# Performance work log

Measured on AMD Instinct MI355X. Metric: run time of the kernel, lower is better.

The kernel has to match this reference:

```python
import math
import jax, jax.numpy as jnp
from jax import lax

D_MODEL = 1024
BATCH = 16
SEQ = 2048
DEPTH = 4

GRID_W = 64
CTX_LEN = 256
N_MIXERS = 3
N_MOD = 9
D_FF = 2816
MACARON_W = 0.5
NORM_EPS = 1e-6
NEG_INF = -1e9

DA_HEADS = 8
DA_HEAD_DIM = 64
DA_Q_BLOCK = 128
ROPE_BASE = 10000.0
ROPE_PAIRS = DA_HEAD_DIM // 4

NA_HEADS = 16
NA_HEAD_DIM = D_MODEL // NA_HEADS
NA_ROWS = 8
NA_COLS = 16

RW_HEAD = 64
RW_HEADS = D_MODEL // RW_HEAD
RW_DECAY_LORA = 64
RW_AAA_LORA = 64
RW_GATE_LORA = 160
RW_LN_EPS = 64e-5


def _rmsnorm(h, g):
    hf = h.astype(jnp.float32)
    hf = hf * lax.rsqrt(jnp.mean(hf * hf, axis=-1, keepdims=True) + NORM_EPS)
    return hf.astype(h.dtype) * g


def _modulate(h, shift, scale):
    return h * (1 + scale) + shift


def _ffn_sublayer(h, mod, g_pre, g_post, w_in, w_out):
    shift, scale, gate = mod
    u = _modulate(_rmsnorm(h, g_pre), shift, scale)
    a, b = jnp.split(u @ w_in, 2, axis=-1)
    y = (jax.nn.silu(a) * b) @ w_out
    return h + MACARON_W * gate * _rmsnorm(y, g_post)


def _axial_rope_tables(seq_len):
    t = jnp.arange(seq_len)
    pos = jnp.stack([t // GRID_W, t % GRID_W], axis=-1).astype(jnp.float32)
    freq = ROPE_BASE ** (-jnp.arange(ROPE_PAIRS, dtype=jnp.float32) / ROPE_PAIRS)
    ang = pos[:, :, None] * freq
    return jnp.cos(ang), jnp.sin(ang)


def _axial_rope(x, cos, sin):
    d = x.shape[-1]
    xr = x.reshape(x.shape[:-1] + (2, 2, d // 4))
    x1, x2 = xr[..., 0, :], xr[..., 1, :]
    bshape = (cos.shape[0],) + (1,) * (x.ndim - 3) + (2, d // 4)
    c = cos.reshape(bshape).astype(x.dtype)
    s = sin.reshape(bshape).astype(x.dtype)
    return jnp.stack([x1 * c - x2 * s, x2 * c + x1 * s], axis=-2).reshape(x.shape)


def _attend(q, k, v):
    s = jnp.einsum('bthd,bkhd->bhtk', q, k).astype(jnp.float32)
    p = jax.nn.softmax(s, axis=-1).astype(v.dtype)
    return jnp.einsum('bhtk,bkhd->bthd', p, v)


def _diff_attend(q, k, v, lam):
    s = jnp.einsum('bthjd,bkhjd->bhjtk', q, k).astype(jnp.float32)
    p = jax.nn.softmax(s, axis=-1)
    p = p[:, :, 0] - lam.astype(jnp.float32) * p[:, :, 1]
    return jnp.einsum('bhtk,bkhe->bthe', p.astype(v.dtype), v)


def _diff_attention(uc, ux, w_in, w_out, lam_vec, subln_g, lam_init, cos, sin, need_ctx):
    B, S, D = ux.shape
    H, d = DA_HEADS, DA_HEAD_DIM

    def proj(u):
        L = u.shape[1]
        q, k, v = jnp.split(u @ w_in, 3, axis=-1)
        return (q.reshape(B, L, H, 2, d) * d ** -0.5, k.reshape(B, L, H, 2, d), v.reshape(B, L, H, 2 * d))

    qc, kc, vc = proj(uc)
    qx, kx, vx = proj(ux)
    qx = _axial_rope(qx, cos, sin)
    kx = _axial_rope(kx, cos, sin)
    lam = (jnp.exp(jnp.sum(lam_vec[0] * lam_vec[1])) - jnp.exp(jnp.sum(lam_vec[2] * lam_vec[3]))
           + lam_init)
    k_all = jnp.concatenate([kc, kx], axis=1)
    v_all = jnp.concatenate([vc, vx], axis=1)
    nb = S // DA_Q_BLOCK
    qb = jnp.moveaxis(qx.reshape(B, nb, DA_Q_BLOCK, H, 2, d), 1, 0)
    ox = lax.map(lambda q: _diff_attend(q, k_all, v_all, lam), qb)
    ox = jnp.moveaxis(ox, 0, 1).reshape(B, S, H, 2 * d)

    def out(o):
        o = _rmsnorm(o, subln_g) * (1 - lam_init)
        return o.reshape(o.shape[0], o.shape[1], H * 2 * d) @ w_out

    yx = out(ox)
    yc = out(_diff_attend(qc, kc, vc, lam)) if need_ctx else None
    return yc, yx


def _neighbourhood_attention(uc, ux, w_in, w_out, rpb, need_ctx):
    B, S, D = ux.shape
    C = uc.shape[1]
    H, d = NA_HEADS, NA_HEAD_DIM
    rows = S // GRID_W
    kr = min(NA_ROWS, rows)

    def proj(u):
        L = u.shape[1]
        q, k, v = jnp.split(u @ w_in, 3, axis=-1)
        return q.reshape(B, L, H, d) * d ** -0.5, k.reshape(B, L, H, d), v.reshape(B, L, H, d)

    qc, kc, vc = proj(uc)
    qx, kx, vx = proj(ux)
    q_grid = qx.reshape(B, rows, GRID_W, H, d)
    k_grid = kx.reshape(B, rows, GRID_W, H, d)
    v_grid = vx.reshape(B, rows, GRID_W, H, d)
    col = jnp.arange(GRID_W)
    col_start = jnp.clip(col - NA_COLS // 2, 0, GRID_W - NA_COLS)
    col_in = (col[None, :] >= col_start[:, None]) & (col[None, :] < col_start[:, None] + NA_COLS)
    col_off = jnp.clip(col[None, :] - col[:, None] + NA_COLS - 1, 0, 2 * NA_COLS - 2)
    col_bias = jnp.where(col_in, rpb[:, :, col_off].astype(jnp.float32), NEG_INF)

    def row_block(r):
        rs = jnp.clip(r - kr // 2, 0, rows - kr)
        q = lax.dynamic_index_in_dim(q_grid, r, axis=1, keepdims=False)
        kb = lax.dynamic_slice_in_dim(k_grid, rs, kr, axis=1)
        vb = lax.dynamic_slice_in_dim(v_grid, rs, kr, axis=1)
        bias = jnp.swapaxes(col_bias[:, rs + jnp.arange(kr) - r + NA_ROWS - 1], 1, 2)
        s_lat = jnp.einsum('bqhd,brkhd->bhqrk', q, kb).astype(jnp.float32) + bias
        s_ctx = jnp.einsum('bqhd,bchd->bhqc', q, kc).astype(jnp.float32)
        s = jnp.concatenate([s_ctx, s_lat.reshape(B, H, GRID_W, kr * GRID_W)], axis=-1)
        p = jax.nn.softmax(s, axis=-1).astype(vx.dtype)
        p_ctx = p[..., :C]
        p_lat = p[..., C:].reshape(B, H, GRID_W, kr, GRID_W)
        return (jnp.einsum('bhqc,bchd->bqhd', p_ctx, vc)
                + jnp.einsum('bhqrk,brkhd->bqhd', p_lat, vb))

    ox = lax.map(row_block, jnp.arange(rows))
    yx = jnp.moveaxis(ox, 0, 1).reshape(B, S, D) @ w_out
    yc = _attend(qc, kc, vc).reshape(B, C, D) @ w_out if need_ctx else None
    return yc, yx


def _rwkv7_prep(u, mu, w_in, w0, w1, w2, a0, a1, a2, g1, g2, k_k, k_a):
    B, L, D = u.shape
    H, N = RW_HEADS, RW_HEAD
    f32 = jnp.float32
    zero = jnp.zeros_like(u[:, :1])
    xx = 0.5 * (jnp.concatenate([zero, u[:, :-1]], axis=1) + jnp.concatenate([u[:, 1:], zero], axis=1)) - u
    xr, xw, xk, xv, xa, xg = [u + xx * mu[j] for j in range(6)]
    w_r, w_k, w_v = jnp.split(w_in, 3, axis=1)
    r = xr @ w_r
    k = xk @ w_k
    v = xv @ w_v
    lora_w = jnp.einsum('zblr,zrd->zbld', jnp.tanh(jnp.einsum('bld,zdr->zblr', xw, w1)), w2)
    w_log = -jax.nn.softplus(-(w0[:, None, None, :] + lora_w).astype(f32)) - 0.5
    decay = jnp.exp(-jnp.exp(w_log))
    a = jax.nn.sigmoid(a0[:, None, None, :]
                       + jnp.einsum('zblr,zrd->zbld', jnp.einsum('bld,zdr->zblr', xa, a1), a2))
    g = jax.nn.sigmoid(xg @ g1) @ g2
    kk = (k * k_k).reshape(B, L, H, N).astype(f32)
    kk = kk / jnp.maximum(jnp.linalg.norm(kk, axis=-1, keepdims=True), 1e-12)
    kd = k[None] * (1 + (a - 1) * k_a)

    def heads(t):
        return t.reshape(t.shape[:-1] + (H, N)).astype(f32)

    def two(t):
        return jnp.broadcast_to(t, (2,) + t.shape)

    def orient(t):
        t = jnp.stack([t[0], jnp.flip(t[1], axis=1)])
        return jnp.moveaxis(t, 2, 0)

    scan_in = (orient(two(heads(r))), orient(heads(decay)), orient(heads(kd)),
               orient(two(heads(v))), orient(two(-kk)), orient(kk[None] * heads(a)))
    return scan_in, (r, kd, v, g)


def _wkv7_scan(state0, r, w, k, v, a, b):
    def step(S, inp):
        rt, wt, kt, vt, at, bt = inp
        sa = jnp.einsum('zbhvk,zbhk->zbhv', S, at)
        S = S * wt[..., None, :] + sa[..., :, None] * bt[..., None, :] + vt[..., :, None] * kt[..., None, :]
        return S, jnp.einsum('zbhvk,zbhk->zbhv', S, rt)
    return lax.scan(step, state0, (r, w, k, v, a, b))


def _rwkv7_readout(y, r, kd, v, g, r_k, ln_g, ln_b, w_out):
    B, L, D = r.shape
    H, N = RW_HEADS, RW_HEAD
    y = jnp.moveaxis(y, 0, 2)
    y = y[0] + jnp.flip(y[1], axis=1)
    mean = jnp.mean(y, axis=-1, keepdims=True)
    var = jnp.mean(jnp.square(y - mean), axis=-1, keepdims=True)
    y = ((y - mean) * lax.rsqrt(var + RW_LN_EPS)).reshape(B, L, D).astype(r.dtype) * ln_g + ln_b
    rh = r.reshape(B, L, H, N)
    kh = (kd[0] + kd[1]).reshape(B, L, H, N)
    bonus = jnp.sum(rh * kh * r_k, axis=-1, keepdims=True) * v.reshape(B, L, H, N)
    return ((y + bonus.reshape(B, L, D)) * g) @ w_out


def _rwkv7_mixer(uc, ux, mu, w_in, w_out, w0, w1, w2, a0, a1, a2, g1, g2, k_k, k_a, r_k,
                 ln_g, ln_b, need_ctx):
    B = ux.shape[0]
    in_c, aux_c = _rwkv7_prep(uc, mu, w_in, w0, w1, w2, a0, a1, a2, g1, g2, k_k, k_a)
    in_x, aux_x = _rwkv7_prep(ux, mu, w_in, w0, w1, w2, a0, a1, a2, g1, g2, k_k, k_a)
    s0 = jnp.zeros((2, B, RW_HEADS, RW_HEAD, RW_HEAD), jnp.float32)
    s_ctx, y_c = _wkv7_scan(s0, *in_c)
    _, y_x = _wkv7_scan(s_ctx, *in_x)
    yx = _rwkv7_readout(y_x, *aux_x, r_k, ln_g, ln_b, w_out)
    yc = _rwkv7_readout(y_c, *aux_c, r_k, ln_g, ln_b, w_out) if need_ctx else None
    return yc, yx


def setup_inputs(seed: int = 0) -> dict:
    key = jax.random.key(seed)
    ks = iter(jax.random.split(key, 48))
    f32 = jnp.float32
    D, F = D_MODEL, D_FF
    n_a, n_b, n_c = [len(range(m, DEPTH, N_MIXERS)) for m in range(N_MIXERS)]

    def nrm(shape, scale):
        return jax.random.normal(next(ks), shape, f32) * scale

    def gain(shape):
        return 1.0 + nrm(shape, 0.05)

    return {
        'x': nrm((BATCH, SEQ, D), 1.0),
        'c': nrm((BATCH, D), 1.0),
        'ctx': nrm((BATCH, CTX_LEN, D), 1.0),
        'c_ctx': nrm((D,), 1.0),
        'ada_w': nrm((DEPTH, D, N_MOD * D), 0.5 * D ** -0.5),
        'ada_b': nrm((DEPTH, N_MOD * D), 0.02),
        'norm_g': gain((DEPTH, 6, D)),
        'ffn_w_in': nrm((DEPTH, 2, D, 2 * F), D ** -0.5),
        'ffn_w_out': nrm((DEPTH, 2, F, D), F ** -0.5),
        'da_w_in': nrm((n_a, D, 3 * D), D ** -0.5),
        'da_w_out': nrm((n_a, D, D), D ** -0.5),
        'da_lambda': nrm((n_a, 4, DA_HEAD_DIM), 0.1),
        'da_subln_g': gain((n_a, 2 * DA_HEAD_DIM)),
        'na_w_in': nrm((n_b, D, 3 * D), D ** -0.5),
        'na_w_out': nrm((n_b, D, D), D ** -0.5),
        'na_rpb': nrm((n_b, NA_HEADS, 2 * NA_ROWS - 1, 2 * NA_COLS - 1), 0.2),
        'rw_mu': jax.random.uniform(next(ks), (n_c, 6, D), f32),
        'rw_w_in': nrm((n_c, D, 3 * D), D ** -0.5),
        'rw_w_out': nrm((n_c, D, D), D ** -0.5),
        'rw_w0': jax.random.uniform(next(ks), (n_c, 2, D), f32, -6.0, -1.0),
        'rw_w1': nrm((n_c, 2, D, RW_DECAY_LORA), D ** -0.5),
        'rw_w2': nrm((n_c, 2, RW_DECAY_LORA, D), 0.1 * RW_DECAY_LORA ** -0.5),
# ... rest of the reference not shown
```

## Files before the change

kernel.hip:

```cpp
#include <hip/hip_runtime.h>
#include <hip/hip_cooperative_groups.h>
#include <cstdio>
#include <cstdint>
namespace cg = cooperative_groups;
#ifndef REP_MASK
#define REP_MASK 0
#endif

#define LAS __attribute__((address_space(3)))
#define DI __device__ __forceinline__
typedef unsigned short bf16_t;
typedef short bf16x8 __attribute__((ext_vector_type(8)));
typedef short s16x4 __attribute__((ext_vector_type(4)));
typedef float f32x2 __attribute__((ext_vector_type(2)));
typedef float f32x4 __attribute__((ext_vector_type(4)));
typedef float f32x16 __attribute__((ext_vector_type(16)));
typedef unsigned u32x4 __attribute__((ext_vector_type(4)));
typedef unsigned u32x2 __attribute__((ext_vector_type(2)));
typedef __bf16 bf2_t __attribute__((ext_vector_type(2)));

constexpr int DM = 1024, NB = 16, SEQ = 2048, CTX = 256, LROW = 2304, MROWS = NB * LROW, FF = 2816, NMOD = 9216;
constexpr float NORM_EPS = 1e-6f;
constexpr float LOG2E = 1.4426950408889634f;
constexpr float QSCALE = 0.125f * LOG2E;
// ... 330 lines not shown
    }
    __syncthreads();
    convert_layer(F, ws, 0);
}

struct RowPass {
    const float* hsrc_lat; const float* hsrc_ctx; float* hdst_lat; float* hdst_ctx;
    const bf16_t* Y;
    const float* gpost; int gate_idx; float coef; int lpost;
    const float* gpre; int shift_idx; int lpre;
    bf16_t* U; int ldu; int skip_ctx;
};
DI void row_pass(Frame& F, unsigned char* ws, const RowPass& P, int row_lo, int row_hi, int widx, int nw) {
    const float* MOD = (const float*)(ws + WS_MOD);
    const int rpw = (row_hi - row_lo + nw - 1) / nw;
    const int rbeg = row_lo + widx * rpw, rend = min(rbeg + rpw, row_hi);
    if (rbeg >= rend) return;
    const int l4 = 4 * F.lane;
    f32x4 gpo[4], gpr[4], gat[4], shf[4], scl[4];
#pragma unroll
    for (int j = 0; j < 4; ++j) { gpo[j] = *(const f32x4*)(P.gpost + l4 + 256 * j); gpr[j] = P.gpre ? *(const f32x4*)(P.gpre + l4 + 256 * j) : (f32x4){0.f, 0.f, 0.f, 0.f}; }
    int cur_mrow = -1;
    f32x4 hn[4]; u32x2 yn[4];
#define RP_ADDR(row, isctx, hoff) const int _b = (row) / LROW, _t = (row) % LROW; const bool isctx = _t < CTX; \
        const size_t hoff = isctx ? ((size_t)_b * CTX + _t) * DM : ((size_t)_b * SEQ + (_t - CTX)) * DM;
#define RP_LOAD(row) do { RP_ADDR(row, ic_, ho_) if (!(ic_ && P.skip_ctx)) { const float* hs_ = (ic_ ? P.hsrc_ctx : P.hsrc_lat) + ho_ + l4; \
        _Pragma("unroll") for (int j = 0; j < 4; ++j) hn[j] = *(const f32x4*)(hs_ + 256 * j); \
        if (P.Y) { const bf16_t* yr_ = P.Y + (size_t)(row) * DM + l4; _Pragma("unroll") for (int j = 0; j < 4; ++j) yn[j] = *(const u32x2*)(yr_ + 256 * j); } } } while (0)
    RP_LOAD(rbeg);
    for (int row = rbeg; row < rend; ++row) {
        f32x4 h[4]; u32x2 yv[4];
#pragma unroll
        for (int j = 0; j < 4; ++j) { h[j] = hn[j]; yv[j] = yn[j]; }
        if (row + 1 < rend) RP_LOAD(row + 1);
        RP_ADDR(row, isctx, hoff)
        if (isctx && P.skip_ctx) continue;
        float* hd = (isctx ? P.hdst_ctx : P.hdst_lat) + hoff + l4;
        const bool copy_h = ((isctx ? P.hsrc_ctx : P.hsrc_lat) != (isctx ? P.hdst_ctx : P.hdst_lat));
        const int mrow = isctx ? 16 : _b;
        if (mrow != cur_mrow) { cur_mrow = mrow;
            const float* gate = MOD + ((size_t)P.lpost * 17 + mrow) * NMOD + P.gate_idx * DM + l4;
            const float* sh = MOD + ((size_t)P.lpre * 17 + mrow) * NMOD + P.shift_idx * DM + l4;
#pragma unroll
            for (int j = 0; j < 4; ++j) { gat[j] = *(const f32x4*)(gate + 256 * j) * P.coef; shf[j] = *(const f32x4*)(sh + 256 * j); scl[j] = *(const f32x4*)(sh + DM + 256 * j) + 1.f; } }
        if (P.Y) {
            f32x4 y[4]; float ss = 0.f;
#pragma unroll
            for (int j = 0; j < 4; ++j) { y[j] = (f32x4){bflo(yv[j].x), bfhi(yv[j].x), bflo(yv[j].y), bfhi(yv[j].y)};
                ss += (y[j].x * y[j].x + y[j].y * y[j].y) + (y[j].z * y[j].z + y[j].w * y[j].w); }
            const float rstd = 1.f / sqrtf(wave_sum(ss) * (1.f / DM) + NORM_EPS);
#pragma unroll
            for (int j = 0; j < 4; ++j) h[j] = h[j] + gat[j] * ((y[j] * rstd) * gpo[j]);
        }
        if (P.Y || copy_h) {
#pragma unroll
            for (int j = 0; j < 4; ++j) *(f32x4*)(hd + 256 * j) = h[j];
        }
        if (P.gpre) {
            float ss = 0.f;
#pragma unroll
            for (int j = 0; j < 4; ++j) ss += (h[j].x * h[j].x + h[j].y * h[j].y) + (h[j].z * h[j].z + h[j].w * h[j].w);
            const float rstd = 1.f / sqrtf(wave_sum(ss) * (1.f / DM) + NORM_EPS);
            bf16_t* ur = P.U + (size_t)row * P.ldu + l4;
#pragma unroll
            for (int j = 0; j < 4; ++j) { const f32x4 u = ((h[j] * rstd) * gpr[j]) * scl[j] + shf[j];
                *(u32x2*)(ur + 256 * j) = (u32x2){pk2(u.x, u.y), pk2(u.z, u.w)}; }
        }
    }
#undef RP_ADDR
#undef RP_LOAD
}

DI void xx_pass(Frame& F, unsigned char* ws) {
    bf16_t* U = (bf16_t*)(ws + WS_U);
    u32x4 nc[2], np[2], nn[2];
#define XX_LOAD(row_) do { const int t_ = (row_) % LROW; const bool fi_ = (t_ == 0) || (t_ == CTX), la_ = (t_ == CTX - 1) || (t_ == LROW - 1); \
        const bf16_t* ur_ = U + (size_t)(row_) * 2048 + 8 * F.lane; \
        _Pragma("unroll") for (int j = 0; j < 2; ++j) { nc[j] = *(const u32x4*)(ur_ + 512 * j); np[j] = (u32x4){0u, 0u, 0u, 0u}; nn[j] = np[j]; \
            if (!fi_) np[j] = *(const u32x4*)(ur_ - 2048 + 512 * j); if (!la_) nn[j] = *(const u32x4*)(ur_ + 2048 + 512 * j); } } while (0)
    if (F.gw < MROWS) XX_LOAD(F.gw);
    for (int row = F.gw; row < MROWS; row += F.NGW) {
        u32x4 c[2], p[2], n[2];
#pragma unroll
        for (int j = 0; j < 2; ++j) { c[j] = nc[j]; p[j] = np[j]; n[j] = nn[j]; }
        if (row + F.NGW < MROWS) XX_LOAD(row + F.NGW);
        bf16_t* ur = U + (size_t)row * 2048 + 8 * F.lane;
#pragma unroll
        for (int j = 0; j < 2; ++j) {
            u32x4 o;
#pragma unroll
            for (int e = 0; e < 4; ++e) { const float lo = 0.5f * (bflo(p[j][e]) + bflo(n[j][e])) - bflo(c[j][e]); const float hi = 0.5f * (bfhi(p[j][e]) + bfhi(n[j][e])) - bfhi(c[j][e]); o[e] = pk2(lo, hi); }
            *(u32x4*)(ur + 1024 + 512 * j) = o;
        }
    }
#undef XX_LOAD
}

DI f32x16 mfma32(bf16x8 a, bf16x8 b, f32x16 c) { return __builtin_amdgcn_mfma_f32_32x32x16_bf16(a, b, c, 0, 0, 0); }
DI bf16x8 pack8(const f32x16& x, int s) { u32x4 p; p.x = pk2(x[8 * s], x[8 * s + 1]); p.y = pk2(x[8 * s + 2], x[8 * s + 3]); p.z = pk2(x[8 * s + 4], x[8 * s + 5]); p.w = pk2(x[8 * s + 6], x[8 * s + 7]); return __builtin_bit_cast(bf16x8, p); }
typedef short v4i16_t __attribute__((ext_vector_type(4)));
DI s16x4 vtr(LAS const unsigned char* p) { return __builtin_bit_cast(s16x4, __builtin_amdgcn_ds_read_tr16_b64_v4i16((LAS v4i16_t*)p)); }
DI float max3f(float a, float b, float c) { return __builtin_fmaxf(__builtin_fmaxf(a, b), c); }
DI float max16(const f32x16& p) { float a = max3f(p[0], p[1], p[2]), b = max3f(p[3], p[4], p[5]);
    a = max3f(a, p[6], p[7]); b = max3f(b, p[8], p[9]); a = max3f(a, p[10], p[11]); b = max3f(b, p[12], p[13]); a = max3f(a, p[14], p[15]); return __builtin_fmaxf(a, b); }

template <int NDB>
DI void softmax_pv(f32x16& p0, f32x16& p1, f32x16 (&o)[NDB], f32x16& negm, float& m_run, float& l_run, const bool first, LAS float* wsf, LAS const unsigned char* Vb, int KP, int r, int hh, int lane) {
    const int i16 = lane & 15, q4 = i16 >> 2, p4 = i16 & 3, g1 = (lane >> 4) & 1;
    LAS const unsigned char* vl = Vb + (4 * hh + q4) * 64 + 32 * g1 + 8 * p4;
    s16x4 flo[2][NDB], fhi[2][NDB];
#pragma unroll
    for (int d = 0; d < NDB; ++d) { flo[0][d] = vtr(vl + d * 4096); fhi[0][d] = vtr(vl + 8 * 64 + d * 4096); }
    __builtin_amdgcn_sched_barrier(0);
    float mx = __builtin_fmaxf(max16(p0), max16(p1)); mx = __builtin_fmaxf(mx, __shfl_xor(mx, 32));
    if (first || __any(mx > 8.f)) {
        const float delta = first ? mx : __builtin_fmaxf(mx, 0.f);
        m_run += delta;
#pragma unroll
        for (int i = 0; i < 16; ++i) { p0[i] -= delta; p1[i] -= delta; negm[i] = -m_run; }
        if (!first) {
            const float alpha = __builtin_amdgcn_exp2f(-delta);
            l_run *= alpha;
            if (hh == 0) wsf[r] = alpha;
#pragma unroll
            for (int g4 = 0; g4 < 4; ++g4) { const f32x4 a4 = *(const LAS f32x4*)(wsf + 8 * g4 + 4 * hh);
#pragma unroll
                for (int d = 0; d < NDB; ++d)
#pragma unroll
                    for (int e = 0; e < 4; ++e) o[d][4 * g4 + e] *= a4[e]; }
        }
    }
    f32x2 ls2 = {0.f, 0.f};
#pragma unroll
    for (int i = 0; i < 16; i += 2) {
        p0[i] = __builtin_amdgcn_exp2f(p0[i]); p0[i + 1] = __builtin_amdgcn_exp2f(p0[i + 1]); p1[i] = __builtin_amdgcn_exp2f(p1[i]); p1[i + 1] = __builtin_amdgcn_exp2f(p1[i + 1]);
        ls2 += (f32x2){p0[i], p0[i + 1]}; ls2 += (f32x2){p1[i], p1[i + 1]};
    }
    l_run += ls2.x + ls2.y;
    const bf16x8 pa[4] = {pack8(p0, 0), pack8(p0, 1), pack8(p1, 0), pack8(p1, 1)};
#pragma unroll
    for (int k = 0; k < 4; ++k) {
        if (k + 1 < 4) {
            LAS const unsigned char* vk = vl + 16 * (k + 1) * 64;
#pragma unroll
            for (int d = 0; d < NDB; ++d) { flo[(k + 1) & 1][d] = vtr(vk + d * 4096); fhi[(k + 1) & 1][d] = vtr(vk + 8 * 64 + d * 4096); }
        }
        __builtin_amdgcn_sched_barrier(0);
#pragma unroll
        for (int d = 0; d < NDB; ++d) { const bf16x8 vb = __builtin_shufflevector(flo[k & 1][d], fhi[k & 1][d], 0, 1, 2, 3, 4, 5, 6, 7); o[d] = mfma32(pa[k], vb, o[d]); }
        __builtin_amdgcn_sched_barrier(0);
    }
}

DI void da_unit(LAS unsigned char* lds, const int tid, const bf16_t* QKV, bf16_t* O, int q_row0, int kv_row0, int NT, int h, float lam, float one_m_li, const float* subg) {
    const int lane = tid & 63, wid = __builtin_amdgcn_readfirstlane(tid >> 6), r = lane & 31, hh = lane >> 5;
    const int qg = wid >> 1, j = wid & 1;
    constexpr int KP = 272, STG = 2 * 64 * KP;
    LAS float* wsf = (LAS float*)(lds + 2 * STG) + wid * 64;
    const bf16_t* gbase = QKV + (size_t)(kv_row0 + (tid >> 4)) * 3072 + 1024 + h * 128 + (tid & 15) * 8;
    const int lbase = (tid >> 4) * KP + (tid & 15) * 16;
    const int vbase = ((tid & 15) >> 2) * 4096 + (tid >> 4) * 64 + (tid & 3) * 16;
    u32x4 st[4];
#define DA_LOAD(t) do { _Pragma("unroll") for (int i = 0; i < 4; ++i) st[i] = *(const u32x4*)(gbase + (size_t)(t) * 64 * 3072 + (size_t)(i & 1) * 32 * 3072 + (i >> 1) * 1024); } while (0)
#define DA_STORE(buf) do { _Pragma("unroll") for (int i = 0; i < 2; ++i) { *(LAS u32x4*)(lds + (buf) * STG + lbase + i * 32 * KP) = st[i]; *(LAS u32x4*)(lds + (buf) * STG + 64 * KP + vbase + i * 32 * 64) = st[2 + i]; } } while (0)
    const bf16_t* qp = QKV + (size_t)(q_row0 + 32 * qg + r) * 3072 + h * 128 + j * 64 + 8 * hh;
    bf16x8 qr[4];
#pragma unroll
    for (int d0 = 0; d0 < 4; ++d0) qr[d0] = *(const bf16x8*)(qp + 16 * d0);
    f32x16 o[4];
#pragma unroll
    for (int d = 0; d < 4; ++d)
#pragma unroll
        for (int i = 0; i < 16; ++i) o[d][i] = 0.f;
    float m_run = 0.f, l_run = 0.f;
    f32x16 negm;
#pragma unroll
    for (int i = 0; i < 16; ++i) negm[i] = 0.f;
    DA_LOAD(0); DA_STORE(0); __syncthreads();
    for (int t = 0; t < NT; ++t) {
        const int cur = t & 1;
        if (t + 1 < NT) DA_LOAD(t + 1);
        LAS const unsigned char* Kb = lds + cur * STG + j * 128 + r * KP + hh * 16;
        LAS const unsigned char* Vb = lds + cur * STG + 64 * KP;
        f32x16 p0 = negm, p1 = negm;
#pragma unroll
        for (int d0 = 0; d0 < 4; ++d0) { const bf16x8 k0 = *(const LAS bf16x8*)(Kb + d0 * 32), k1 = *(const LAS bf16x8*)(Kb + 32 * KP + d0 * 32);
            p0 = mfma32(k0, qr[d0], p0); p1 = mfma32(k1, qr[d0], p1); }
        softmax_pv<4>(p0, p1, o, negm, m_run, l_run, t == 0, wsf, Vb, KP, r, hh, lane);
        if (t + 1 < NT) DA_STORE(cur ^ 1);
        LDS_BARRIER();
    }
#undef DA_LOAD
#undef DA_STORE
    const float lt = l_run + __shfl_xor(l_run, 32);
    if (hh == 0) wsf[r] = 1.f / lt;
    float rl[16];
#pragma unroll
    for (int g4 = 0; g4 < 4; ++g4) { const f32x4 a4 = *(const LAS f32x4*)(wsf + 8 * g4 + 4 * hh);
#pragma unroll
        for (int e = 0; e < 4; ++e) rl[4 * g4 + e] = a4[e]; }
    LAS float* R = (LAS float*)lds + qg * 32 * 132;
    if (j == 1) {
#pragma unroll
        for (int d = 0; d < 4; ++d)
#pragma unroll
            for (int i = 0; i < 16; ++i) R[((i & 3) + 8 * (i >> 2) + 4 * hh) * 132 + d * 32 + r] = o[d][i] * rl[i] * lam;
    }
    __syncthreads();
    if (j == 0) {
#pragma unroll
        for (int d = 0; d < 4; ++d)
#pragma unroll
            for (int i = 0; i < 16; ++i) { const int idx = ((i & 3) + 8 * (i >> 2) + 4 * hh) * 132 + d * 32 + r; R[idx] = o[d][i] * rl[i] - R[idx]; }
    }
    __syncthreads();
    {
        const int row = tid >> 2, qtr = tid & 3;
        LAS const float* rp = (LAS const float*)lds + (row >> 5) * 32 * 132 + (row & 31) * 132 + qtr * 32;
        f32x4 v[8]; float ss = 0.f;
#pragma unroll
        for (int c = 0; c < 8; ++c) { v[c] = *(const LAS f32x4*)(rp + 4 * c); ss += (v[c].x * v[c].x + v[c].y * v[c].y) + (v[c].z * v[c].z + v[c].w * v[c].w); }
        ss += __shfl_xor(ss, 1); ss += __shfl_xor(ss, 2);
        const float rs = one_m_li / sqrtf(ss * (1.f / 128.f) + NORM_EPS);
        bf16_t* op = O + (size_t)(q_row0 + row) * DM + h * 128 + qtr * 32;
        const float* gp = subg + qtr * 32;
#pragma unroll
        for (int c = 0; c < 4; ++c) { const f32x4 g0 = *(const f32x4*)(gp + 8 * c), g1 = *(const f32x4*)(gp + 8 * c + 4); const f32x4 a = v[2 * c] * rs * g0, b = v[2 * c + 1] * rs * g1;
            *(u32x4*)(op + 8 * c) = (u32x4){pk2(a.x, a.y), pk2(a.z, a.w), pk2(b.x, b.y), pk2(b.z, b.w)}; }
    }
    __syncthreads();
}

DI void da_phase(Frame& F, unsigned char* ws, int l) {
    const bf16_t* QKV = (const bf16_t*)(ws + WS_ACT); bf16_t* O = (bf16_t*)(ws + WS_U);
    const int slot = l / 3; const bool last = (l == 3);
    const float* lamv = (const float*)(ws + WS_LAM); const float lam = lamv[2 * slot], li = lamv[2 * slot + 1];
    const float* subg = F.in[I_DASUB] + slot * 128;
    const int nunits = 2048 + (last ? 0 : 256);
    for (int u = F.vcu; u < nunits; u += F.G) {
        if (u < 2048) { const int bh = u >> 4, qt = u & 15, b = bh >> 3, h = bh & 7;
            da_unit(F.lds, F.tid, QKV, O, b * LROW + CTX + qt * 128, b * LROW, 36, h, lam, 1.f - li, subg); }
        else { const int v = u - 2048, bh = v >> 1, qt = v & 1, b = bh >> 3, h = bh & 7;
            da_unit(F.lds, F.tid, QKV, O, b * LROW + qt * 128, b * LROW, 4, h, lam, 1.f - li, subg); }
    }
}

DI void na_unit(LAS unsigned char* lds, const int tid, const bf16_t* QKV, bf16_t* O, const float* rpb, int b, int h, int R, int ctxq) {
    const int lane = tid & 63, wid = __builtin_amdgcn_readfirstlane(tid >> 6), r = lane & 31, hh = lane >> 5;
    constexpr int KP = 144, STG = 2 * 64 * KP;
    LAS float* wsf = (LAS float*)(lds + 2 * STG) + wid * 64;
    LAS float* rpbL = (LAS float*)(lds + 2 * STG + 2048);
    const int rw = 4 * R + (wid >> 1), cq = 32 * (wid & 1) + r;
    const int rs_w = min(max(rw - 4, 0), 24);
    const int rlo = min(max(4 * R - 4, 0), 24), rhi = min(max(4 * R - 1, 0), 24) + 7;
    const int NT = ctxq ? 4 : 4 + (rhi - rlo + 1);
    const int q_row = ctxq ? b * LROW + 32 * wid + r : b * LROW + CTX + R * 256 + 32 * wid + r;
    if (!ctxq) for (int i = tid; i < 465; i += 512) rpbL[i] = rpb[h * 465 + i] * LOG2E;
    const int srow = tid >> 3, sch = tid & 7;
    const bf16_t* gb = QKV + (size_t)(b * LROW) * 3072 + 1024 + h * 64 + sch * 8;
    const int lbase = srow * KP + sch * 16;
    u32x4 st[2];
#define NA_ROW(t) ((t) < 4 ? 64 * (t) : CTX + (rlo + (t) - 4) * 64)
#define NA_LOAD(t) do { const bf16_t* _g = gb + (size_t)(NA_ROW(t) + srow) * 3072; st[0] = *(const u32x4*)_g; st[1] = *(const u32x4*)(_g + 1024); } while (0)
#define NA_STORE(buf) do { *(LAS u32x4*)(lds + (buf) * STG + lbase) = st[0]; *(LAS u32x4*)(lds + (buf) * STG + 64 * KP + (sch >> 2) * 4096 + srow * 64 + (sch & 3) * 16) = st[1]; } while (0)
    const bf16_t* qp = QKV + (size_t)q_row * 3072 + h * 64 + 8 * hh;
    bf16x8 qr[4];
#pragma unroll
    for (int d0 = 0; d0 < 4; ++d0) qr[d0] = *(const bf16x8*)(qp + 16 * d0);
    f32x16 o[2];
#pragma unroll
    for (int d = 0; d < 2; ++d)
#pragma unroll
        for (int i = 0; i < 16; ++i) o[d][i] = 0.f;
    float m_run = 0.f, l_run = 0.f;
    f32x16 negm;
#pragma unroll
    for (int i = 0; i < 16; ++i) negm[i] = 0.f;
    const int cs = min(max(cq - 8, 0), 48);
    NA_LOAD(0); NA_STORE(0); __syncthreads();
    for (int t = 0; t < NT; ++t) {
        const int cur = t & 1;
        if (t + 1 < NT) NA_LOAD(t + 1);
        const int ri = rlo + t - 4;
        const bool active = (t < 4) || (ri >= rs_w && ri <= rs_w + 7);
        if (active) {
            LAS const unsigned char* Kb = lds + cur * STG + r * KP + hh * 16;
            LAS const unsigned char* Vb = lds + cur * STG + 64 * KP;
            f32x16 p0 = negm, p1 = negm;
#pragma unroll
            for (int d0 = 0; d0 < 4; ++d0) { const bf16x8 k0 = *(const LAS bf16x8*)(Kb + d0 * 32), k1 = *(const LAS bf16x8*)(Kb + 32 * KP + d0 * 32);
                p0 = mfma32(k0, qr[d0], p0); p1 = mfma32(k1, qr[d0], p1); }
            if (t >= 4) {
                LAS const float* bt = rpbL + (ri - rw + 7) * 31 + 15 - cq;
#pragma unroll
                for (int i = 0; i < 16; ++i) { const int ck = (i & 3) + 8 * (i >> 2) + 4 * hh;
                    { const bool in = (ck >= cs) && (ck < cs + 16); const float bv = bt[in ? ck : cq]; p0[i] = in ? p0[i] + bv : -1e30f; }
                    { const int ck2 = ck + 32; const bool in = (ck2 >= cs) && (ck2 < cs + 16); const float bv = bt[in ? ck2 : cq]; p1[i] = in ? p1[i] + bv : -1e30f; } }
            }
            softmax_pv<2>(p0, p1, o, negm, m_run, l_run, t == 0, wsf, Vb, KP, r, hh, lane);
        }
        if (t + 1 < NT) NA_STORE(cur ^ 1);
        LDS_BARRIER();
    }
#undef NA_ROW
#undef NA_LOAD
#undef NA_STORE
    const float lt = l_run + __shfl_xor(l_run, 32);
    if (hh == 0) wsf[r] = 1.f / lt;
    const int orow0 = (ctxq ? b * LROW : b * LROW + CTX + R * 256) + 32 * wid;
#pragma unroll
    for (int g4 = 0; g4 < 4; ++g4) { const f32x4 a4 = *(const LAS f32x4*)(wsf + 8 * g4 + 4 * hh);
#pragma unroll
        for (int e = 0; e < 4; ++e) { const int i = 4 * g4 + e; const int q = 8 * g4 + 4 * hh + e;
            bf16_t* op = O + (size_t)(orow0 + q) * DM + h * 64 + r;
            op[0] = (bf16_t)(pk2(o[0][i] * a4[e], 0.f) & 0xffffu); op[32] = (bf16_t)(pk2(o[1][i] * a4[e], 0.f) & 0xffffu); } }
    __syncthreads();
}

DI void na_phase(Frame& F, unsigned char* ws) {
    const bf16_t* QKV = (const bf16_t*)(ws + WS_ACT); bf16_t* O = (bf16_t*)(ws + WS_U);
    for (int u = F.vcu; u < 2048 + 256; u += F.G) {
        if (u < 2048) { const int bh = u >> 3, R = u & 7; na_unit(F.lds, F.tid, QKV, O, F.in[I_NARPB], bh >> 4, bh & 15, R, 0); }
        else { const int bh = u - 2048; na_unit(F.lds, F.tid, QKV, O, F.in[I_NARPB], bh >> 4, bh & 15, 0, 1); }
    }
}

template <int CTRL> DI float dppf(float x) { return __int_as_float(__builtin_amdgcn_update_dpp(0, __float_as_int(x), CTRL, 0xf, 0xf, false)); }
DI float allred8(float x) {
    float a, b, c;
    asm volatile("s_nop 1\n\tv_add_f32_dpp %0, %1, %1 row_half_mirror row_mask:0xf bank_mask:0xf bound_ctrl:1" : "=v"(a) : "v"(x));
    asm volatile("s_nop 1\n\tv_add_f32_dpp %0, %1, %1 quad_perm:[1,0,3,2] row_mask:0xf bank_mask:0xf bound_ctrl:1" : "=v"(b) : "v"(a));
    asm volatile("s_nop 1\n\tv_add_f32_dpp %0, %1, %1 quad_perm:[2,3,0,1] row_mask:0xf bank_mask:0xf bound_ctrl:1" : "=v"(c) : "v"(b));
    return c;
}
DI float allred8_ref(float x) { x += dppf<0x141>(x); x += dppf<0xB1>(x); x += dppf<0x4E>(x); return x; }
DI float allred16(float x) { x += dppf<0x128>(x); x += dppf<0x124>(x); x += dppf<0x122>(x); x += dppf<0x121>(x); return x; }
DI void rwkv_scan(Frame& F, unsigned char* ws) {
    const bf16_t* X = (const bf16_t*)(ws + WS_ACT);
    bf16_t* Y0 = (bf16_t*)(ws + WS_U) + (size_t)MROWS * DM;
    bf16_t* Y1 = (bf16_t*)(ws + WS_Y);
    float* CD = (float*)(ws + WS_CD);
    const int tid = F.tid, lane = F.lane, g = tid >> 8, gt = tid & 255, gwv = (tid >> 6) & 3;
    LAS float* buf = (LAS float*)(F.lds) + g * 5120;
    LAS float* ybuf0 = (LAS float*)(F.lds + 40960) + g * 2048;
// ... 347 lines not shown
```

Measured before the change: 9.933 ms.

## Software-pipeline diff-attention PV with softmax of next tile via triple-buffered LDS

```diff
diff --git a/kernel.hip b/kernel.hip
--- a/kernel.hip
+++ b/kernel.hip
@@ -506,17 +506,71 @@
     }
 }
 
+DI void da_pv_plain(const bf16x8 (&pa)[4], f32x16 (&o)[4], LAS const unsigned char* Vb, int hh, int lane) {
+    const int i16 = lane & 15, q4 = i16 >> 2, p4 = i16 & 3, g1 = (lane >> 4) & 1;
+    LAS const unsigned char* vl = Vb + (4 * hh + q4) * 64 + 32 * g1 + 8 * p4;
+#pragma unroll
+    for (int k = 0; k < 4; ++k) {
+        s16x4 lo[4], hi[4];
+#pragma unroll
+        for (int d = 0; d < 4; ++d) { lo[d] = vtr(vl + 16 * k * 64 + d * 4096); hi[d] = vtr(vl + 16 * k * 64 + 8 * 64 + d * 4096); }
+#pragma unroll
+        for (int d = 0; d < 4; ++d) { const bf16x8 vb = __builtin_shufflevector(lo[d], hi[d], 0, 1, 2, 3, 4, 5, 6, 7); o[d] = mfma32(pa[k], vb, o[d]); }
+    }
+}
+DI void da_step(f32x16& p0, f32x16& p1, f32x16 (&o)[4], float& m_run, float& l_run, bf16x8 (&pa)[4], const bool first, LAS float* wsf, LAS const unsigned char* Vprev, int r, int hh, int lane) {
+    float mx = __builtin_fmaxf(max16(p0), max16(p1)); mx = __builtin_fmaxf(mx, __shfl_xor(mx, 32));
+    const bool need = first || __any(mx > 8.f);
+    float delta = 0.f;
+    if (need) { delta = first ? mx : __builtin_fmaxf(mx, 0.f); m_run += delta;
+#pragma unroll
+        for (int i = 0; i < 16; ++i) { p0[i] -= delta; p1[i] -= delta; } }
+    const int i16 = lane & 15, q4 = i16 >> 2, p4 = i16 & 3, g1 = (lane >> 4) & 1;
+    LAS const unsigned char* vl = Vprev + (4 * hh + q4) * 64 + 32 * g1 + 8 * p4;
+    s16x4 flo[2][4], fhi[2][4];
+#pragma unroll
+    for (int d = 0; d < 4; ++d) { flo[0][d] = vtr(vl + d * 4096); fhi[0][d] = vtr(vl + 8 * 64 + d * 4096); }
+    u32x4 pn[4]; f32x2 ls2 = {0.f, 0.f};
+#pragma unroll
+    for (int k = 0; k < 4; ++k) {
+#pragma unroll
+        for (int d = 0; d < 4; ++d) {
+            __builtin_amdgcn_sched_barrier(0);
+            { const bf16x8 vb = __builtin_shufflevector(flo[k & 1][d], fhi[k & 1][d], 0, 1, 2, 3, 4, 5, 6, 7); o[d] = mfma32(pa[k], vb, o[d]); }
+            if (k + 1 < 4) { flo[(k + 1) & 1][d] = vtr(vl + 16 * (k + 1) * 64 + d * 4096); fhi[(k + 1) & 1][d] = vtr(vl + 16 * (k + 1) * 64 + 8 * 64 + d * 4096); }
+            const int i = 8 * (k & 1) + 2 * d;
+            if (k < 2) { p0[i] = __builtin_amdgcn_exp2f(p0[i]); p0[i + 1] = __builtin_amdgcn_exp2f(p0[i + 1]); ls2 += (f32x2){p0[i], p0[i + 1]}; pn[k][d] = pk2(p0[i], p0[i + 1]); }
+            else       { p1[i] = __builtin_amdgcn_exp2f(p1[i]); p1[i + 1] = __builtin_amdgcn_exp2f(p1[i + 1]); ls2 += (f32x2){p1[i], p1[i + 1]}; pn[k][d] = pk2(p1[i], p1[i + 1]); }
+        }
+    }
+    __builtin_amdgcn_sched_barrier(0);
+#pragma unroll
+    for (int k = 0; k < 4; ++k) pa[k] = __builtin_bit_cast(bf16x8, pn[k]);
+    if (need && !first) {
+        const float alpha = __builtin_amdgcn_exp2f(-delta);
+        l_run *= alpha;
+        if (hh == 0) wsf[r] = alpha;
+#pragma unroll
+        for (int g4 = 0; g4 < 4; ++g4) { const f32x4 a4 = *(const LAS f32x4*)(wsf + 8 * g4 + 4 * hh);
+#pragma unroll
+            for (int d = 0; d < 4; ++d)
+#pragma unroll
+                for (int e = 0; e < 4; ++e) o[d][4 * g4 + e] *= a4[e]; }
+    }
+    l_run += ls2.x + ls2.y;
+}
+
 DI void da_unit(LAS unsigned char* lds, const int tid, const bf16_t* QKV, bf16_t* O, int q_row0, int kv_row0, int NT, int h, float lam, float one_m_li, const float* subg) {
     const int lane = tid & 63, wid = __builtin_amdgcn_readfirstlane(tid >> 6), r = lane & 31, hh = lane >> 5;
     const int qg = wid >> 1, j = wid & 1;
     constexpr int KP = 272, STG = 2 * 64 * KP;
-    LAS float* wsf = (LAS float*)(lds + 2 * STG) + wid * 64;
+    LAS float* wsf = (LAS float*)(lds + 3 * STG) + wid * 64;
     const bf16_t* gbase = QKV + (size_t)(kv_row0 + (tid >> 4)) * 3072 + 1024 + h * 128 + (tid & 15) * 8;
     const int lbase = (tid >> 4) * KP + (tid & 15) * 16;
-    const int vbase = ((tid & 15) >> 2) * 4096 + (tid >> 4) * 64 + (tid & 3) * 16;
+    const int vbase = 64 * KP + ((tid & 15) >> 2) * 4096 + (tid >> 4) * 64 + (tid & 3) * 16;
     u32x4 st[4];
 #define DA_LOAD(t) do { _Pragma("unroll") for (int i = 0; i < 4; ++i) st[i] = *(const u32x4*)(gbase + (size_t)(t) * 64 * 3072 + (size_t)(i & 1) * 32 * 3072 + (i >> 1) * 1024); } while (0)
-#define DA_STORE(buf) do { _Pragma("unroll") for (int i = 0; i < 2; ++i) { *(LAS u32x4*)(lds + (buf) * STG + lbase + i * 32 * KP) = st[i]; *(LAS u32x4*)(lds + (buf) * STG + 64 * KP + vbase + i * 32 * 64) = st[2 + i]; } } while (0)
+#define DA_STORE(boff) do { _Pragma("unroll") for (int i = 0; i < 2; ++i) { *(LAS u32x4*)(lds + (boff) + lbase + i * 32 * KP) = st[i]; *(LAS u32x4*)(lds + (boff) + vbase + i * 32 * 64) = st[2 + i]; } } while (0)
     const bf16_t* qp = QKV + (size_t)(q_row0 + 32 * qg + r) * 3072 + h * 128 + j * 64 + 8 * hh;
     bf16x8 qr[4];
 #pragma unroll
@@ -527,23 +581,30 @@
 #pragma unroll
         for (int i = 0; i < 16; ++i) o[d][i] = 0.f;
     float m_run = 0.f, l_run = 0.f;
-    f32x16 negm;
-#pragma unroll
-    for (int i = 0; i < 16; ++i) negm[i] = 0.f;
-    DA_LOAD(0); DA_STORE(0); __syncthreads();
+    bf16x8 pa[4];
+#pragma unroll
+    for (int k = 0; k < 4; ++k) pa[k] = (bf16x8){0, 0, 0, 0, 0, 0, 0, 0};
+    DA_LOAD(0); DA_STORE(0);
+    { LAS u32x4* z = (LAS u32x4*)(lds + 2 * STG + 64 * KP) + tid; z[0] = (u32x4){0u, 0u, 0u, 0u}; z[512] = (u32x4){0u, 0u, 0u, 0u}; }
+    __syncthreads();
+    int b_prv = 2 * STG, b_cur = 0, b_nxt = STG;
     for (int t = 0; t < NT; ++t) {
-        const int cur = t & 1;
         if (t + 1 < NT) DA_LOAD(t + 1);
-        LAS const unsigned char* Kb = lds + cur * STG + j * 128 + r * KP + hh * 16;
-        LAS const unsigned char* Vb = lds + cur * STG + 64 * KP;
-        f32x16 p0 = negm, p1 = negm;
+        LAS const unsigned char* Kb = lds + b_cur + j * 128 + r * KP + hh * 16;
+        f32x16 p0, p1;
+        { const float nm = -m_run;
+#pragma unroll
+          for (int i = 0; i < 16; ++i) { p0[i] = nm; p1[i] = nm; } }
 #pragma unroll
         for (int d0 = 0; d0 < 4; ++d0) { const bf16x8 k0 = *(const LAS bf16x8*)(Kb + d0 * 32), k1 = *(const LAS bf16x8*)(Kb + 32 * KP + d0 * 32);
             p0 = mfma32(k0, qr[d0], p0); p1 = mfma32(k1, qr[d0], p1); }
-        softmax_pv<4>(p0, p1, o, negm, m_run, l_run, t == 0, wsf, Vb, KP, r, hh, lane);
-        if (t + 1 < NT) DA_STORE(cur ^ 1);
+        da_step(p0, p1, o, m_run, l_run, pa, t == 0, wsf, lds + b_prv + 64 * KP, r, hh, lane);
+        if (t + 1 < NT) DA_STORE(b_nxt);
         LDS_BARRIER();
-    }
+        { const int tmp_ = b_prv; b_prv = b_cur; b_cur = b_nxt; b_nxt = tmp_; }
+    }
+    da_pv_plain(pa, o, lds + b_prv + 64 * KP, hh, lane);
+    LDS_BARRIER();
 #undef DA_LOAD
 #undef DA_STORE
     const float lt = l_run + __shfl_xor(l_run, 32);
```

After: 9.898 ms. Within noise of the previous version (-0.4%).
